# Optimization experiments

Hardware: AMD Instinct MI355X
Metric: run time of the kernel (lower is better)

Reference implementation:

```python
import jax, jax.numpy as jnp
from jax import lax

D_MODEL = 1024
BATCH = 2
SEQ = 16384
DEPTH = 4

GRID_W = 64
CTX_LEN = 256
N_MIXERS = 3
N_LRU = (DEPTH + 2) // 3
N_MLSTM = (DEPTH + 1) // 3
N_RWKV = DEPTH // 3

LRU_WIDTH = 1280
LRU_BLOCKS = 10
LRU_BS = LRU_WIDTH // LRU_BLOCKS
LRU_C = 8.0
CONV_W = 4

MLSTM_HEADS = 8
MLSTM_DK = 128
MLSTM_DV = 256
MLSTM_QK = MLSTM_HEADS * MLSTM_DK
MLSTM_WIDTH = MLSTM_HEADS * MLSTM_DV
MLSTM_CHUNK = 64

RWKV_HEAD = 64
RWKV_WIDTH = D_MODEL
RWKV_HEADS = RWKV_WIDTH // RWKV_HEAD
DECAY_RANK = 64
ICL_RANK = 64
GN_EPS = 64e-5
NORM_EPS = 1e-6


def rmsnorm(x, g):
    xf = x.astype(jnp.float32)
    y = xf * lax.rsqrt(jnp.mean(xf * xf, axis=-1, keepdims=True) + NORM_EPS)
    return (y * g.astype(jnp.float32)).astype(x.dtype)


def ada_params(cond, w, b):
    m = jax.nn.silu(cond) @ w + b
    return jnp.split(m, 3, axis=-1)


def centred_dwconv(u, w, b):
    k = w.shape[0]
    left = k // 2
    t = u.shape[1]
    up = jnp.pad(u, ((0, 0), (left, k - 1 - left), (0, 0)))
    out = b
    for j in range(k):
        out = out + up[:, j:j + t] * w[j]
    return out


def rglru_coeffs(u, gate_w, gate_b, lam):
    bsz, t, e = u.shape
    uf = u.astype(jnp.float32)
    ub = uf.reshape(bsz, t, LRU_BLOCKS, LRU_BS)
    gates = jnp.einsum('btnj,dgnjk->dgbtnk', ub, gate_w.astype(jnp.float32)).reshape(2, 2, bsz, t, e)
    gates = jax.nn.sigmoid(gates + gate_b[:, :, None, None, :].astype(jnp.float32))
    r, i = gates[:, 0], gates[:, 1]
    log_a = -LRU_C * jax.nn.softplus(-lam.astype(jnp.float32))[:, None, None, :] * r
    a = jnp.exp(log_a)
    b = jnp.sqrt(-jnp.expm1(2.0 * log_a)) * (i * uf[None])
    return a, b


def linear_scan(a, b, h0, reverse):
    def step(h, ab):
        h = ab[0] * h + ab[1]
        return h, h
    h_last, hs = lax.scan(step, h0, (jnp.moveaxis(a, 1, 0), jnp.moveaxis(b, 1, 0)), reverse=reverse)
    return jnp.moveaxis(hs, 0, 1), h_last


def rglru_bidir(a, b, h0):
    hf, lf = linear_scan(a[0], b[0], h0[0], False)
    hb, lb = linear_scan(a[1], b[1], h0[1], True)
    return hf + hb, jnp.stack([lf, lb])


def lru_mixer(hc, hx, w_in, conv_w, conv_b, gate_w, gate_b, lam, w_out, with_ctx):
    def coeffs(h):
        u, z = jnp.split(h @ w_in, 2, axis=-1)
        a, b = rglru_coeffs(centred_dwconv(u, conv_w, conv_b), gate_w, gate_b, lam)
        return a, b, z
    ac, bc, zc = coeffs(hc)
    h0 = jnp.zeros((2, hc.shape[0], LRU_WIDTH), jnp.float32)
    yc, state_c = rglru_bidir(ac, bc, h0)
    ax, bx, zx = coeffs(hx)
    yx, _ = rglru_bidir(ax, bx, state_c)
    out_x = (yx.astype(hx.dtype) * jax.nn.silu(zx)) @ w_out
    out_c = ((yc.astype(hc.dtype) * jax.nn.silu(zc)) @ w_out) if with_ctx else None
    return out_c, out_x


def mlstm_proj(h, w_in, gate_b):
    bsz, t, _ = h.shape
    splits = [MLSTM_QK, 2 * MLSTM_QK, 2 * MLSTM_QK + MLSTM_WIDTH, 2 * MLSTM_QK + 2 * MLSTM_WIDTH]
    q, k, v, z, g = jnp.split(h @ w_in, splits, axis=-1)
    heads = lambda y, d: y.reshape(bsz, t, MLSTM_HEADS, d).transpose(0, 2, 1, 3).astype(jnp.float32)
    q = heads(q, MLSTM_DK)
    k = heads(k, MLSTM_DK) * (MLSTM_DK ** -0.5)
    v = heads(v, MLSTM_DV)
    g = g.reshape(bsz, t, 2, 2, MLSTM_HEADS).astype(jnp.float32) + gate_b.astype(jnp.float32)
    g = g.transpose(2, 3, 0, 4, 1)
    log_i = g[:, 0]
    log_f = jax.nn.log_sigmoid(g[:, 1])
    return q, k, v, z, log_i, log_f


def mlstm_chunk_scan(q, k, v, log_i, log_f, state):
    bsz, nh, t, _ = q.shape
    L = MLSTM_CHUNK
    nc = t // L
    chunks = lambda y: jnp.moveaxis(y.reshape(bsz, nh, nc, L, *y.shape[3:]), 2, 0)
    causal = jnp.tril(jnp.ones((L, L), dtype=bool))

    def step(carry, inp):
        C, n, m = carry
        qc, kc, vc, ic, fc = inp
        bcum = jnp.cumsum(fc, axis=-1)
        logw = jnp.where(causal, bcum[..., :, None] - bcum[..., None, :] + ic[..., None, :], -jnp.inf)
        g = bcum + m[..., None]
        m_t = jnp.maximum(g, jnp.max(logw, axis=-1))
        s = jnp.einsum('bhtd,bhsd->bhts', qc, kc) * jnp.exp(logw - m_t[..., None])
        inter = jnp.exp(g - m_t)
        num = jnp.einsum('bhts,bhsv->bhtv', s, vc) + inter[..., None] * jnp.einsum('bhtd,bhdv->bhtv', qc, C)
        den = jnp.sum(s, axis=-1) + inter * jnp.einsum('bhtd,bhd->bht', qc, n)
        h = num / jnp.maximum(jnp.abs(den), jnp.exp(-m_t))[..., None]
        m_new = m_t[..., -1]
        wgt = jnp.exp(bcum[..., -1:] - bcum + ic - m_new[..., None])
        decay = jnp.exp(bcum[..., -1] + m - m_new)
        C = decay[..., None, None] * C + jnp.einsum('bhs,bhsd,bhsv->bhdv', wgt, kc, vc)
        n = decay[..., None] * n + jnp.einsum('bhs,bhsd->bhd', wgt, kc)
        return (C, n, m_new), h

    state, hs = lax.scan(step, state, (chunks(q), chunks(k), chunks(v), chunks(log_i), chunks(log_f)))
    return jnp.moveaxis(hs, 0, 2).reshape(bsz, nh, t, -1), state


def mlstm_bidir(q, k, v, log_i, log_f, states):
    flip = lambda y: jnp.flip(y, axis=2)
    hf, sf = mlstm_chunk_scan(q, k, v, log_i[0], log_f[0], states[0])
    hb, sb = mlstm_chunk_scan(flip(q), flip(k), flip(v), flip(log_i[1]), flip(log_f[1]), states[1])
    return hf + flip(hb), (sf, sb)


def mlstm_zero_state(bsz):
    return (jnp.zeros((bsz, MLSTM_HEADS, MLSTM_DK, MLSTM_DV), jnp.float32),
            jnp.zeros((bsz, MLSTM_HEADS, MLSTM_DK), jnp.float32),
            jnp.zeros((bsz, MLSTM_HEADS), jnp.float32))


def mlstm_mixer(hc, hx, w_in, gate_b, norm_g, w_out, with_ctx):
    def finish(hsum, z):
        bsz, _, t, _ = hsum.shape
        hn = hsum * lax.rsqrt(jnp.mean(hsum * hsum, axis=-1, keepdims=True) + NORM_EPS)
        hn = hn.transpose(0, 2, 1, 3).reshape(bsz, t, MLSTM_WIDTH) * norm_g
        return (hn.astype(z.dtype) * jax.nn.silu(z)) @ w_out
    qc, kc, vc, zc, ic, fc = mlstm_proj(hc, w_in, gate_b)
    zero = mlstm_zero_state(hc.shape[0])
    hcs, states_c = mlstm_bidir(qc, kc, vc, ic, fc, (zero, zero))
    qx, kx, vx, zx, ix, fx = mlstm_proj(hx, w_in, gate_b)
    hxs, _ = mlstm_bidir(qx, kx, vx, ix, fx, states_c)
    return (finish(hcs, zc) if with_ctx else None), finish(hxs, zx)


def shift_grid(h, rows):
    bsz, t, d = h.shape
    q = d // 4
    g = h.reshape(bsz, rows, GRID_W, d)
    left = jnp.pad(g[:, :, :-1, :q], ((0, 0), (0, 0), (1, 0), (0, 0)))
    right = jnp.pad(g[:, :, 1:, q:2 * q], ((0, 0), (0, 0), (0, 1), (0, 0)))
    up = jnp.pad(g[:, :-1, :, 2 * q:3 * q], ((0, 0), (1, 0), (0, 0), (0, 0)))
    down = jnp.pad(g[:, 1:, :, 3 * q:], ((0, 0), (0, 1), (0, 0), (0, 0)))
    return jnp.concatenate([left, right, up, down], axis=-1).reshape(bsz, t, d)


def shift_seq(h):
    half = h.shape[-1] // 2
    prev = jnp.pad(h[:, :-1, :half], ((0, 0), (1, 0), (0, 0)))
    nxt = jnp.pad(h[:, 1:, half:], ((0, 0), (0, 1), (0, 0)))
    return jnp.concatenate([prev, nxt], axis=-1)


def rwkv7_prep(h, shifted, mu, w_rkvz, w0, w1, w2, a0, a1, a2, k_k, k_a):
    hd = lambda y: y.reshape(*y.shape[:-1], RWKV_HEADS, RWKV_HEAD).astype(jnp.float32)
    xs = h[None] + (shifted - h)[None] * mu[:, None, None, :]
    r, k, v, z = jnp.einsum('gbtd,gde->gbte', xs[:4], w_rkvz)
    w_pre = w0[:, None, None, :] + jnp.einsum('xbtr,xre->xbte', jnp.tanh(jnp.einsum('btd,xdr->xbtr', xs[4], w1)), w2)
    decay = jnp.exp(-jnp.exp(-jax.nn.softplus(-w_pre.astype(jnp.float32)) - 0.5))
    a = jax.nn.sigmoid(a0[:, None, None, :] + jnp.einsum('xbtr,xre->xbte', jnp.einsum('btd,xdr->xbtr', xs[5], a1), a2))
    kk = hd(k * k_k)
    kk = kk / jnp.maximum(jnp.sqrt(jnp.sum(kk * kk, axis=-1, keepdims=True)), 1e-12)
    k_dir = k[None] * (1.0 + (a - 1.0) * k_a)
    return hd(r), hd(decay), kk, hd(a), hd(k_dir), hd(v), z


def rwkv7_scan(r, w, kk, a, k, v, s0, reverse):
    tm = lambda y: jnp.moveaxis(y, 1, 0)
    def step(s, inp):
        r_t, w_t, kk_t, a_t, k_t, v_t = inp
        s = (s * w_t[..., None, :]
             - jnp.einsum('bhvk,bhk->bhv', s, kk_t)[..., None] * (kk_t * a_t)[..., None, :]
             + v_t[..., :, None] * k_t[..., None, :])
        return s, jnp.einsum('bhvk,bhk->bhv', s, r_t)
    s_last, ys = lax.scan(step, s0, tuple(tm(y) for y in (r, w, kk, a, k, v)), reverse=reverse)
    return jnp.moveaxis(ys, 0, 1), s_last


def rwkv7_mixer(hc, hx, rows, mu, w_rkvz, w0, w1, w2, a0, a1, a2, k_k, k_a, r_k, ln_g, ln_b, w_out, with_ctx):
    def run(h, shifted, states):
        r, w, kk, a, k, v, z = rwkv7_prep(h, shifted, mu, w_rkvz, w0, w1, w2, a0, a1, a2, k_k, k_a)
        yf, sf = rwkv7_scan(r, w[0], kk, a[0], k[0], v, states[0], False)
        yb, sb = rwkv7_scan(r, w[1], kk, a[1], k[1], v, states[1], True)
        return (yf + yb, r, k, v, z), jnp.stack([sf, sb])

    def finish(y, r, k, v, z):
        mean = jnp.mean(y, axis=-1, keepdims=True)
        var = jnp.mean(jnp.square(y - mean), axis=-1, keepdims=True)
        y = ((y - mean) * lax.rsqrt(var + GN_EPS) * ln_g.reshape(RWKV_HEADS, RWKV_HEAD)
             + ln_b.reshape(RWKV_HEADS, RWKV_HEAD))
        bonus = jnp.sum(r[None] * k * r_k.reshape(RWKV_HEADS, RWKV_HEAD), axis=(0, -1))[..., None] * v
        y = (y + bonus).reshape(z.shape)
        return (y.astype(z.dtype) * jax.nn.silu(z)) @ w_out

    s0 = jnp.zeros((2, hc.shape[0], RWKV_HEADS, RWKV_HEAD, RWKV_HEAD), jnp.float32)
    parts_c, states_c = run(hc, shift_seq(hc), s0)
    parts_x, _ = run(hx, shift_grid(hx, rows), states_c)
    return (finish(*parts_c) if with_ctx else None), finish(*parts_x)


def setup_inputs(seed: int = 0) -> dict:
    key = jax.random.key(seed)
    ks = iter(jax.random.split(key, 40))
# ... rest of the reference not shown
```

## Files before the change

kernel.hip:

```cpp
#include <hip/hip_runtime.h>
#include <hip/hip_bf16.h>
#include <hip/hip_cooperative_groups.h>
#include <cstdio>
#include <cstring>
#include <type_traits>
namespace cg = cooperative_groups;

#ifndef DUP
#define DUP 0
#endif
#ifndef MEGA
#define MEGA 1
#endif

typedef unsigned short bfr;
using bf16x8 = __attribute__((ext_vector_type(8))) short;
using f32x4 = __attribute__((ext_vector_type(4))) float;

#define R_ 33280
#define BT_ 16640
#define NCH_ 260

#define OFF_XC 0ull
#define OFF_MOD 2097152ull
// ... 436 lines not shown
  float4 xv = *(float4*)(xr + n); float4 gg = *(const float4*)(g + n);
  xv.x += gg.x * v[0]; xv.y += gg.y * v[1]; xv.z += gg.z * v[2]; xv.w += gg.w * v[3]; *(float4*)(xr + n) = xv; } };
struct F_MlIn { char* ACT; __device__ __forceinline__ void operator()(int row, int n, f32x4 v) const {
  if (n < 4096) store4b((bfr*)(ACT + A_QKV) + (size_t)row * 4096 + n, v);
  else if (n < 4128) *(float4*)((float*)(ACT + A_GATE) + (size_t)row * 32 + (n - 4096)) = float4{v[0], v[1], v[2], v[3]}; } };
struct F_MlZ { char* ACT; const float* ng; __device__ __forceinline__ void operator()(int row, int n, f32x4 v) const {
  bfr* hp = (bfr*)(ACT + A_HS) + (size_t)row * 2048 + n; uint2 u = *(const uint2*)hp; float rs = ((const float*)(ACT + A_RSTD))[(size_t)row * 8 + (n >> 8)];
  float4 g4 = *(const float4*)(ng + n); f32x4 o;
  o[0] = blo(u.x) * rs * g4.x * siluf(v[0]); o[1] = bhi(u.x) * rs * g4.y * siluf(v[1]); o[2] = blo(u.y) * rs * g4.z * siluf(v[2]); o[3] = bhi(u.y) * rs * g4.w * siluf(v[3]);
  store4b(hp, o); } };
struct F_R7In { char* ACT; __device__ __forceinline__ void operator()(int row, int n, f32x4 v) const {
  if (n < 4096) store4b((bfr*)(ACT + A_RKVZ) + (size_t)row * 4096 + n, v);
  else if (n < 4224) { f32x4 t;
#pragma unroll
    for (int q = 0; q < 4; q++) t[q] = tanhf(v[q]);
    store4b((bfr*)(ACT + A_WM) + (size_t)row * 128 + (n - 4096), t); }
  else store4b((bfr*)(ACT + A_AM) + (size_t)row * 128 + (n - 4224), v); } };

template <class G> __device__ __forceinline__ void gemm_phase(const P& p, const Ctx& c, char* smem) {
  const int total = 130 * G::NT;
  for (int it = blockIdx.x; it < total; it += gridDim.x) gemm_tile<G>(p, c, it / G::NT, it % G::NT, smem);
}

__device__ __forceinline__ void ph_pre(const P& p, char* smem) {
  float* sm = (float*)smem; const int tid = ltid();
  const int nprep = prep_count(0), ngemv = 192, ncopy = 4160;
  if (blockIdx.x == 0) for (int i = tid; i < 5120; i += 512) p.CL[i] = 8.f * softplusf(-p.lru_lam[i]);
  for (int it = blockIdx.x; it < nprep + ngemv + ncopy; it += gridDim.x) {
    if (it < nprep) { prep_item(p, 0, it, sm); continue; }
    int i2 = it - nprep;
    if (i2 < ngemv) {
      int l = i2 / 48, cgp = i2 % 48;
      for (int i = tid; i < 3072; i += 512) { int cnd = i >> 10, k = i & 1023; float v = cnd == 0 ? p.c[k] : cnd == 1 ? p.c[1024 + k] : p.c_ctx[k]; sm[i] = siluf(v); }
      __syncthreads();
      int kq = tid >> 6, col = cgp * 64 + (tid & 63); const float* w = p.mod_w + (size_t)l * 1024 * 3072 + col;
      float a0 = 0.f, a1 = 0.f, a2 = 0.f;
      for (int k = kq * 128; k < kq * 128 + 128; k++) { float wv = w[(size_t)k * 3072]; a0 += sm[k] * wv; a1 += sm[1024 + k] * wv; a2 += sm[2048 + k] * wv; }
      float* red = sm + 3072; red[tid * 3] = a0; red[tid * 3 + 1] = a1; red[tid * 3 + 2] = a2;
      __syncthreads();
      if (tid < 64) { float bias = p.mod_b[(size_t)l * 3072 + col];
        for (int cnd = 0; cnd < 3; cnd++) { float s = bias; for (int q = 0; q < 8; q++) s += red[(q * 64 + tid) * 3 + cnd]; p.MOD[(size_t)(l * 3 + cnd) * 3072 + col] = s; } }
      __syncthreads();
      continue;
    }
    i2 -= ngemv;
    for (int q = 0; q < 4; q++) { int idx = i2 * 2048 + q * 512 + tid; int row = idx >> 8, c4 = idx & 255; int b = row / BT_, o = row - b * BT_;
// ... 99 lines not shown
}
__device__ __forceinline__ void ph_ml_stat(const P& p) {
  const bfr* HS = (const bfr*)(p.ACT + A_HS); float* RS = (float*)(p.ACT + A_RSTD);
  const int lane = ltid() & 63, wid = ltid() >> 6;
  for (int it = blockIdx.x; it < 4160; it += gridDim.x) {
    int row = it * 8 + wid; const bfr* hp = HS + (size_t)row * 2048 + lane * 32; float ss = 0.f;
#pragma unroll
    for (int i = 0; i < 4; i++) { uint4 u = *(const uint4*)(hp + i * 8); float a;
      a = blo(u.x); ss += a * a; a = bhi(u.x); ss += a * a; a = blo(u.y); ss += a * a; a = bhi(u.y); ss += a * a;
      a = blo(u.z); ss += a * a; a = bhi(u.z); ss += a * a; a = blo(u.w); ss += a * a; a = bhi(u.w); ss += a * a; }
    ss += __shfl_xor(ss, 1); ss += __shfl_xor(ss, 2); ss += __shfl_xor(ss, 4);
    if ((lane & 7) == 0) RS[(size_t)row * 8 + (lane >> 3)] = rsqrtf(ss * (1.f / 256.f) + 1e-6f);
  }
}
__device__ __forceinline__ void ph_r7_fin(const P& p, int j) {
  bfr* Y = (bfr*)(p.ACT + A_Y); const bfr* RK = (const bfr*)(p.ACT + A_RKVZ); const float* BON = (const float*)(p.ACT + A_BON);
  const float* lg = p.r7_ln_g + (size_t)j * 1024; const float* lb = p.r7_ln_b + (size_t)j * 1024;
  const int lane = ltid() & 63, wid = ltid() >> 6;
  for (int it = blockIdx.x; it < 4160; it += gridDim.x) {
    int row = it * 8 + wid, ch = lane * 16, hd = lane >> 2;
    float y[16], v[16], z[16];
#pragma unroll
    for (int i = 0; i < 2; i++) {
      uint4 u = *(const uint4*)(Y + (size_t)row * 1024 + ch + i * 8);
      y[i * 8 + 0] = blo(u.x); y[i * 8 + 1] = bhi(u.x); y[i * 8 + 2] = blo(u.y); y[i * 8 + 3] = bhi(u.y); y[i * 8 + 4] = blo(u.z); y[i * 8 + 5] = bhi(u.z); y[i * 8 + 6] = blo(u.w); y[i * 8 + 7] = bhi(u.w);
      u = *(const uint4*)(RK + (size_t)row * 4096 + 2048 + ch + i * 8);
      v[i * 8 + 0] = blo(u.x); v[i * 8 + 1] = bhi(u.x); v[i * 8 + 2] = blo(u.y); v[i * 8 + 3] = bhi(u.y); v[i * 8 + 4] = blo(u.z); v[i * 8 + 5] = bhi(u.z); v[i * 8 + 6] = blo(u.w); v[i * 8 + 7] = bhi(u.w);
      u = *(const uint4*)(RK + (size_t)row * 4096 + 3072 + ch + i * 8);
      z[i * 8 + 0] = blo(u.x); z[i * 8 + 1] = bhi(u.x); z[i * 8 + 2] = blo(u.y); z[i * 8 + 3] = bhi(u.y); z[i * 8 + 4] = blo(u.z); z[i * 8 + 5] = bhi(u.z); z[i * 8 + 6] = blo(u.w); z[i * 8 + 7] = bhi(u.w);
    }
    float s = 0.f;
#pragma unroll
    for (int e = 0; e < 16; e++) s += y[e];
    s += __shfl_xor(s, 1); s += __shfl_xor(s, 2); float mean = s * (1.f / 64.f);
    float q = 0.f;
#pragma unroll
    for (int e = 0; e < 16; e++) { float dlt = y[e] - mean; q += dlt * dlt; }
    q += __shfl_xor(q, 1); q += __shfl_xor(q, 2); float rs = rsqrtf(q * (1.f / 64.f) + 64e-5f);
    float bon = BON[(size_t)row * 16 + hd] + BON[(size_t)(R_ + row) * 16 + hd];
    float o[16];
#pragma unroll
    for (int e = 0; e < 16; e++) { float yn = (y[e] - mean) * rs * lg[ch + e] + lb[ch + e]; o[e] = (yn + bon * v[e]) * siluf(z[e]); }
#pragma unroll
    for (int i = 0; i < 2; i++)
      *(uint4*)(Y + (size_t)row * 1024 + ch + i * 8) = uint4{pk2(o[i * 8], o[i * 8 + 1]), pk2(o[i * 8 + 2], o[i * 8 + 3]), pk2(o[i * 8 + 4], o[i * 8 + 5]), pk2(o[i * 8 + 6], o[i * 8 + 7])};
  }
}

// ... 25 lines not shown
#define ML_ST(i_, PQ, PK) { int idx = tid + 256 * (i_), rho = idx >> 4, c8 = idx & 15; *(uint4*)(sQ + rho * QS + c8 * 8) = PQ; *(uint4*)(sK + rho * QS + c8 * 8) = PK; }
#define ML_COMMIT() { ML_ST(0, pq0, pk0) ML_ST(1, pq1, pk1) ML_ST(2, pq2, pk2) ML_ST(3, pq3, pk3) \
      if (tid < 128) { int rho = tid >> 1, vb = (tid & 1) * 8; \
        sVT[(vb + 0) * VS + rho] = (bfr)(pv.x & 0xffff); sVT[(vb + 1) * VS + rho] = (bfr)(pv.x >> 16); \
        sVT[(vb + 2) * VS + rho] = (bfr)(pv.y & 0xffff); sVT[(vb + 3) * VS + rho] = (bfr)(pv.y >> 16); \
        sVT[(vb + 4) * VS + rho] = (bfr)(pv.z & 0xffff); sVT[(vb + 5) * VS + rho] = (bfr)(pv.z >> 16); \
        sVT[(vb + 6) * VS + rho] = (bfr)(pv.w & 0xffff); sVT[(vb + 7) * VS + rho] = (bfr)(pv.w >> 16); } }
    ML_ISSUE(0)
    __syncthreads();
    for (int s = 0; s < NCH_; s++) {
      const int r0 = ML_ROW0(s);
      ML_COMMIT()
      float mxl, decay;
      {
        int rho = d ? 63 - lane : lane;
        float gi = pgi + gbias[(d * 2 + 0) * 8 + hh], gf = pgf + gbias[(d * 2 + 1) * 8 + hh];
        float fc = fminf(gf, 0.f) - __logf(1.f + __expf(-fabsf(gf)));
        float bc = fc;
        for (int o = 1; o < 64; o <<= 1) { float t = __shfl_up(bc, o); if (lane >= o) bc += t; }
        float e = gi - bc, pm = e;
        for (int o = 1; o < 64; o <<= 1) { float t = __shfl_up(pm, o); if (lane >= o) pm = fmaxf(pm, t); }
        float pml = __shfl(pm, 63), bcl = __shfl(bc, 63);
        mxl = fmaxf(mcur, pml); decay = __expf(mcur - mxl);
        if (w == 0) { sEs[rho] = e; sCt[rho] = -fmaxf(mcur, pm); sBc[rho] = bc; sWg[rho] = __expf(e - mxl); }
        pml = bcl + mxl;
        bcl = mcur; mcur = pml; pml = bcl;
        mxl = pml;
      }
      const float mold = mxl;
      __syncthreads();
      const int rt = 16 * w + l15;
      bfr* hp = HS + (size_t)(r0 + rt) * 2048 + hh * 256 + sl * 16 + 4 * q4;
      bool first; { int rc = (r0 - b * BT_) >> 6; if (d == 0) { int sp = rc < 4 ? 3 - rc : 263 - rc; first = s < sp; } else first = s < rc; }
      unsigned long long uu = 0ull;
      if (!first) uu = __hip_atomic_load((unsigned long long*)hp, __ATOMIC_RELAXED, __HIP_MEMORY_SCOPE_AGENT);
      if (s + 1 < NCH_) ML_ISSUE(s + 1)
      bf16x8 qf[4];
#pragma unroll
      for (int ks = 0; ks < 4; ks++) qf[ks] = *(const bf16x8*)(sQ + (16 * w + l15) * QS + ks * 32 + q4 * 8);
      f32x4 sacc[4];
#pragma unroll
      for (int a = 0; a < 4; a++) { sacc[a] = f32x4{0.f, 0.f, 0.f, 0.f};
#pragma unroll
        for (int ks = 0; ks < 4; ks++) { bf16x8 kf = *(const bf16x8*)(sK + (16 * a + l15) * QS + ks * 32 + q4 * 8); sacc[a] = __builtin_amdgcn_mfma_f32_16x16x32_bf16(kf, qf[ks], sacc[a], 0, 0, 0); } }
      const float ctt = sCt[rt]; float densum = 0.f;
#pragma unroll
      for (int a = 0; a < 4; a++)
#pragma unroll
        for (int jj = 0; jj < 4; jj++) { int rs_ = 16 * a + 4 * q4 + jj; bool valid = d == 0 ? rs_ <= rt : rs_ >= rt;
          float wv = valid ? __expf(ctt + sEs[rs_]) : 0.f; float sv = sacc[a][jj] * wv; sacc[a][jj] = sv; densum += sv; }
      densum += __shfl_xor(densum, 16); densum += __shfl_xor(densum, 32);
      bf16x8 sf[2], vf[2];
#pragma unroll
      for (int ks = 0; ks < 2; ks++) {
#pragma unroll
        for (int jj = 0; jj < 4; jj++) { sf[ks][jj] = (short)f2b(sacc[2 * ks][jj]); sf[ks][4 + jj] = (short)f2b(sacc[2 * ks + 1][jj]); }
        uint2 v0 = *(const uint2*)(sVT + l15 * VS + 32 * ks + 4 * q4), v1 = *(const uint2*)(sVT + l15 * VS + 32 * ks + 16 + 4 * q4);
        uint4 vv = uint4{v0.x, v0.y, v1.x, v1.y}; vf[ks] = *(bf16x8*)&vv;
      }
      f32x4 num = f32x4{0.f, 0.f, 0.f, 0.f}, numC = f32x4{0.f, 0.f, 0.f, 0.f};
#pragma unroll
      for (int ks = 0; ks < 2; ks++) num = __builtin_amdgcn_mfma_f32_16x16x32_bf16(vf[ks], sf[ks], num, 0, 0, 0);
#pragma unroll
      for (int ks = 0; ks < 4; ks++) { bf16x8 cf = *(const bf16x8*)(sCT + l15 * QS + ks * 32 + q4 * 8); numC = __builtin_amdgcn_mfma_f32_16x16x32_bf16(cf, qf[ks], numC, 0, 0, 0); }
      float qn = 0.f;
#pragma unroll
      for (int i = 0; i < 4; i++) { uint4 u = *(const uint4*)(sQ + rt * QS + 32 * q4 + i * 8); const float* nn = sN + 32 * q4 + i * 8;
        qn += blo(u.x) * nn[0] + bhi(u.x) * nn[1] + blo(u.y) * nn[2] + bhi(u.y) * nn[3] + blo(u.z) * nn[4] + bhi(u.z) * nn[5] + blo(u.w) * nn[6] + bhi(u.w) * nn[7]; }
      qn += __shfl_xor(qn, 16); qn += __shfl_xor(qn, 32);
      {
        float inter = __expf(mold + ctt); float den = densum + inter * qn; float dn = fmaxf(fabsf(den), __expf(ctt - sBc[rt])); float inv = __builtin_amdgcn_rcpf(dn);
        f32x4 hv;
#pragma unroll
// ... 49 lines not shown
  for (int ks = 0; ks < 2; ks++) { const int kb = 2 * ks + (q4 >> 1);
    const bool ok = MODE == 1 ? ((kb == 0 && tj == 1) || (kb == 2 && tj == 3)) : (kb < 2 && tj >= 2);
    bf16x8 a = *(const bf16x8*)(X + (16 * ti + l15) * CS + 32 * ks + 8 * q4); bf16x8 bz = bf16x8{0, 0, 0, 0, 0, 0, 0, 0};
    if (ok) bz = *(const bf16x8*)(YT + (16 * tj + l15) * CS + 32 * ks + 8 * q4);
    acc = __builtin_amdgcn_mfma_f32_16x16x32_bf16(a, bz, acc, 0, 0, 0); }
  return acc;
}
__device__ __forceinline__ void st_row(bfr* dst, int r0, int c, f32x4 v) {
#pragma unroll
  for (int jj = 0; jj < 4; jj++) dst[(r0 + jj) * CS + c] = f2b(v[jj]); }
__device__ __forceinline__ void st_tr(bfr* dst, int r0, int c, f32x4 v) { store4b(dst + c * CS + r0, v); }
__device__ __forceinline__ f32x4 ld_row(const bfr* src, int r0, int c) { f32x4 v;
#pragma unroll
  for (int jj = 0; jj < 4; jj++) v[jj] = b2f(src[(r0 + jj) * CS + c]);
  return v; }
__device__ __forceinline__ f32x4 ld_tr(const bfr* src, int r0, int c) { uint2 u = *(const uint2*)(src + c * CS + r0); return f32x4{blo(u.x), bhi(u.x), blo(u.y), bhi(u.y)}; }

__device__ __forceinline__ void ph_r7_ca(const P& p, int j, int win, char* smem) {
  float* LW = (float*)(smem + 7 * 9216); float* AT = (float*)(smem + 9 * 9216); float* WL = (float*)(smem + 14 * 9216);
  const bfr* RK = (const bfr*)(p.ACT + A_RKVZ); const bfr* WMb = (const bfr*)(p.ACT + A_WM); const bfr* AMb = (const bfr*)(p.ACT + A_AM);
  float* BON = (float*)(p.ACT + A_BON); bfr* WB = p.H;
  const float* kkp = p.r7_k_k + (size_t)j * 1024; const float* kap = p.r7_k_a + (size_t)j * 1024; const float* rkp = p.r7_r_k + (size_t)j * 1024;
  const int tid = ltid(), lane = tid & 63, w = tid >> 6, l15 = lane & 15, q4 = lane >> 4, ti = w >> 1, tj0 = (w & 1) * 2;
  const int c0 = win * 65;
  for (int it = blockIdx.x; it < 4160; it += gridDim.x) {
    const int chain = it / 65, cl = it - chain * 65, c = c0 + cl, d = chain & 1, b = chain >> 5, h = (chain >> 1) & 15;
    {
      const int rowA = rowmap(d, b, 64 * c + 16 * ti + l15);
      const float* w0 = p.r7_w0 + (size_t)(j * 2 + d) * 1024 + h * 64; const float* a0 = p.r7_a0 + (size_t)(j * 2 + d) * 1024 + h * 64;
#pragma unroll
      for (int tt = 0; tt < 2; tt++) { const int tj = tj0 + tt; f32x4 aw = f32x4{0.f, 0.f, 0.f, 0.f}, aa = aw;
#pragma unroll
        for (int ks = 0; ks < 2; ks++) {
          bf16x8 xw = *(const bf16x8*)(WMb + (size_t)rowA * 128 + d * 64 + 32 * ks + 8 * q4), xa = *(const bf16x8*)(AMb + (size_t)rowA * 128 + d * 64 + 32 * ks + 8 * q4);
          bf16x8 yw = *(const bf16x8*)(p.W + WR_UP + d * 65536 + (size_t)(h * 64 + 16 * tj + l15) * 64 + 32 * ks + 8 * q4);
          bf16x8 ya = *(const bf16x8*)(p.W + WR_UP + (2 + d) * 65536 + (size_t)(h * 64 + 16 * tj + l15) * 64 + 32 * ks + 8 * q4);
          aw = __builtin_amdgcn_mfma_f32_16x16x32_bf16(xw, yw, aw, 0, 0, 0); aa = __builtin_amdgcn_mfma_f32_16x16x32_bf16(xa, ya, aa, 0, 0, 0); }
        const int ch = 16 * tj + l15; const float w0v = w0[ch], a0v = a0[ch];
#pragma unroll
        for (int jj = 0; jj < 4; jj++) { const int tau = 16 * ti + 4 * q4 + jj; LW[tau * 64 + ch] = -0.6065306597126334f * sigm(w0v + aw[jj]); AT[tau * 64 + ch] = sigm(a0v + aa[jj]); }
      }
    }
    __syncthreads();
    if (tid < 64) { float acc = 0.f;
#pragma unroll 8
      for (int t = 0; t < 64; t++) { acc += LW[t * 64 + tid]; LW[t * 64 + tid] = acc; } }
    __syncthreads();
    {
      const int tau = tid >> 3, sc = tid & 7, col = h * 64 + sc * 8; const int row = rowmap(d, b, 64 * c + tau);
// ... 67 lines not shown
      for (int tt = 0; tt < 2; tt++) { const int tj = tj0 + tt, r0 = 16 * ti + 4 * q4, cc = 16 * tj + l15; st_row(CSLOT(13), r0, cc, cmm_mask<1>(CSLOT(2), CSLOT(8), ti, tj, l15, q4)); }
      __syncthreads();
#pragma unroll
      for (int tt = 0; tt < 2; tt++) { const int tj = tj0 + tt, r0 = 16 * ti + 4 * q4, cc = 16 * tj + l15;
        f32x4 v = ld_row(CSLOT(2), r0, cc) - cmm(CSLOT(13), CSLOT(12), ti, tj, l15, q4); st_row(CSLOT(0), r0, cc, v); st_tr(CSLOT(1), r0, cc, v); }
      __syncthreads();
#pragma unroll
      for (int tt = 0; tt < 2; tt++) { const int tj = tj0 + tt, r0 = 16 * ti + 4 * q4, cc = 16 * tj + l15; st_row(CSLOT(13), r0, cc, cmm_mask<2>(CSLOT(0), CSLOT(8), ti, tj, l15, q4)); }
      __syncthreads();
#pragma unroll
      for (int tt = 0; tt < 2; tt++) { const int tj = tj0 + tt, r0 = 16 * ti + 4 * q4, cc = 16 * tj + l15;
        f32x4 v = ld_row(CSLOT(0), r0, cc) - cmm(CSLOT(13), CSLOT(1), ti, tj, l15, q4);
#pragma unroll
        for (int jj = 0; jj < 4; jj++) if (r0 + jj == cc) v[jj] -= 1.f;
        st_row(CSLOT(2), r0, cc, v); }
      __syncthreads();
    }
#pragma unroll
    for (int tt = 0; tt < 2; tt++) { const int tj = tj0 + tt, r0 = 16 * ti + 4 * q4, cc = 16 * tj + l15;
      f32x4 g = cmm(CSLOT(10), CSLOT(2), ti, tj, l15, q4) + ld_row(CSLOT(10), r0, cc); st_row(CSLOT(12), r0, cc, g);
      f32x4 hh = cmm(CSLOT(5), CSLOT(2), ti, tj, l15, q4) + ld_row(CSLOT(5), r0, cc); st_row(CSLOT(13), r0, cc, hh); }
    __syncthreads();
    {
      bfr* out = WB + (size_t)(chain * 65 + cl) * 16384;
#pragma unroll
      for (int tt = 0; tt < 2; tt++) { const int tj = tj0 + tt, r0 = 16 * ti + 4 * q4, cc = 16 * tj + l15;
        f32x4 v = ld_tr(CSLOT(3), r0, cc) - cmm(CSLOT(4), CSLOT(12), ti, tj, l15, q4);
        store4b(out + cc * 64 + r0, v);
        v = ld_tr(CSLOT(11), r0, cc) - cmm(CSLOT(9), CSLOT(12), ti, tj, l15, q4);
        store4b(out + 4096 + cc * 64 + r0, v);
        v = -cmm(CSLOT(4), CSLOT(13), ti, tj, l15, q4);
#pragma unroll
        for (int jj = 0; jj < 4; jj++) if (r0 + jj == cc) v[jj] += WL[cc];
        store4b(out + 8192 + cc * 64 + r0, v);
        v = ld_tr(CSLOT(6), r0, cc) - cmm(CSLOT(9), CSLOT(13), ti, tj, l15, q4);
        store4b(out + 12288 + cc * 64 + r0, v);
      }
    }
    __syncthreads();
  }
}

__device__ __forceinline__ void ph_r7_cb(const P& p, int win, int d, char* smem) {
  bfr* Sh = (bfr*)smem; bfr* Sl = Sh + 2 * 16 * CS; bfr* VT = Sl + 2 * 16 * CS;
  const bfr* WB = p.H; const bfr* RK = (const bfr*)(p.ACT + A_RKVZ); bfr* Y = (bfr*)(p.ACT + A_Y); bfr* SST = (bfr*)(p.ACT + A_SST);
  const int tid = ltid(), lane = tid & 63, w = tid >> 6, l15 = lane & 15, q4 = lane >> 4;
  const int c0 = win * 65;
  for (int it = blockIdx.x; it < 128; it += gridDim.x) {
    const int b = it >> 6, h = (it >> 2) & 15, rg = it & 3, chain = (b * 16 + h) * 2 + d;
    bfr* sst = SST + (size_t)(chain * 4 + rg) * 2048;
    __syncthreads();
    if (tid < 256) { const int hl = tid >> 7, e = tid & 127, rr = e >> 3, c8 = e & 7; uint4 v = uint4{0u, 0u, 0u, 0u};
      if (win > 0) v = *(const uint4*)(sst + hl * 1024 + rr * 64 + c8 * 8);
      *(uint4*)((hl ? Sl : Sh) + rr * CS + c8 * 8) = v; }
    const int vtau = tid >> 3, vp = tid & 7;
    { const int row = rowmap(d, b, 64 * c0 + vtau); unsigned vv = *(const unsigned*)(RK + (size_t)row * 4096 + 2048 + h * 64 + rg * 16 + 2 * vp);
      VT[(2 * vp) * CS + vtau] = (bfr)(vv & 0xffff); VT[(2 * vp + 1) * CS + vtau] = (bfr)(vv >> 16); }
    const bfr* bbase = WB + (size_t)(chain * 65) * 16384 + (w < 4 ? 8192 + (16 * w + l15) * 64 : (16 * (w - 4) + l15) * 64) + 8 * q4;
    bf16x8 rb1[4][2], rb2[4][2]; unsigned rv[4]; uint2 ry[4];
#define CB_FIRST(c_) ({ const int rc_ = d == 0 ? (c_) : ((c_) < 4 ? 3 - (c_) : 263 - (c_)); const int cb_ = rc_ < 4 ? 3 - rc_ : 263 - rc_; d == 0 ? (win <= cb_ / 65) : (win < rc_ / 65); })
#define CB_LOAD(u_, s_) { const int ss_ = (s_) < 65 ? (s_) : 64; const bfr* bp_ = bbase + (size_t)ss_ * 16384; \
      rb1[u_][0] = *(const bf16x8*)bp_; rb1[u_][1] = *(const bf16x8*)(bp_ + 32); rb2[u_][0] = *(const bf16x8*)(bp_ + 4096); rb2[u_][1] = *(const bf16x8*)(bp_ + 4096 + 32); \
      const int sv_ = ss_ + 1 < 65 ? ss_ + 1 : 64; const int rowv_ = rowmap(d, b, 64 * (c0 + sv_) + vtau); \
      rv[u_] = *(const unsigned*)(RK + (size_t)rowv_ * 4096 + 2048 + h * 64 + rg * 16 + 2 * vp); \
      ry[u_] = uint2{0u, 0u}; if (w >= 4 && !CB_FIRST(c0 + ss_)) { const int rowy_ = rowmap(d, b, 64 * (c0 + ss_) + 16 * (w - 4) + l15); ry[u_] = *(const uint2*)(Y + (size_t)rowy_ * 1024 + h * 64 + rg * 16 + 4 * q4); } }
    CB_LOAD(0, 0) CB_LOAD(1, 1) CB_LOAD(2, 2) CB_LOAD(3, 3)
    __syncthreads();
    for (int g = 0; g < 17; g++) {
#pragma unroll
      for (int u = 0; u < 4; u++) {
        const int s = 4 * g + u;
        if (s < 65) {
          const int cur = s & 1, nxt = cur ^ 1, c = c0 + s;
          bf16x8 sh[2], sl[2], vt[2];
#pragma unroll
          for (int ks = 0; ks < 2; ks++) { sh[ks] = *(const bf16x8*)(Sh + (cur * 16 + l15) * CS + 32 * ks + 8 * q4); sl[ks] = *(const bf16x8*)(Sl + (cur * 16 + l15) * CS + 32 * ks + 8 * q4);
            vt[ks] = *(const bf16x8*)(VT + (cur * 16 + l15) * CS + 32 * ks + 8 * q4); }
          f32x4 a1 = f32x4{0.f, 0.f, 0.f, 0.f}, a2 = a1;
#pragma unroll
          for (int ks = 0; ks < 2; ks++) { a1 = __builtin_amdgcn_mfma_f32_16x16x32_bf16(sh[ks], rb1[u][ks], a1, 0, 0, 0); a2 = __builtin_amdgcn_mfma_f32_16x16x32_bf16(vt[ks], rb2[u][ks], a2, 0, 0, 0); }
#pragma unroll
          for (int ks = 0; ks < 2; ks++) a1 = __builtin_amdgcn_mfma_f32_16x16x32_bf16(sl[ks], rb1[u][ks], a1, 0, 0, 0);
          a1 = a1 + a2;
          if (w < 4) {
#pragma unroll
            for (int jj = 0; jj < 4; jj++) { const bfr hi = f2b(a1[jj]); Sh[(nxt * 16 + 4 * q4 + jj) * CS + 16 * w + l15] = hi; Sl[(nxt * 16 + 4 * q4 + jj) * CS + 16 * w + l15] = f2b(a1[jj] - b2f(hi)); }
          } else {
            const int rowy = rowmap(d, b, 64 * c + 16 * (w - 4) + l15);
            a1[0] += blo(ry[u].x); a1[1] += bhi(ry[u].x); a1[2] += blo(ry[u].y); a1[3] += bhi(ry[u].y);
            store4b(Y + (size_t)rowy * 1024 + h * 64 + rg * 16 + 4 * q4, a1);
          }
          if (s + 1 < 65) { VT[(nxt * 16 + 2 * vp) * CS + vtau] = (bfr)(rv[u] & 0xffff); VT[(nxt * 16 + 2 * vp + 1) * CS + vtau] = (bfr)(rv[u] >> 16); }
          if (s + 4 < 65) CB_LOAD(u, s + 4)
          __syncthreads();
        }
      }
    }
    if (tid < 256) { const int hl = tid >> 7, e = tid & 127, rr = e >> 3, c8 = e & 7; *(uint4*)(sst + hl * 1024 + rr * 64 + c8 * 8) = *(const uint4*)((hl ? Sl : Sh) + (16 + rr) * CS + c8 * 8); }
  }
}

__device__ __forceinline__ void run_phase(const P& p, int ph, int layer, int d, char* smem) {
  Ctx c; c.layer = layer; c.j = layer / 3; c.d = d; c.wc = layer < 3 ? 1 : 0;
  switch (ph) {
    case PH_PRE: ph_pre(p, smem); break;
    case PH_NORM: ph_norm(p, layer, smem); break;
    case PH_LRU_IN: big_gemm(smem, p.H, p.W, 2560, 1024, F_LruIn{p.ACT}); break;
    case PH_LRU_CONV: ph_lru_conv(p, c.j); break;
    case PH_LRU_GATE: gemm_phase<G_LruGate>(p, c, smem); break;
    case PH_LRU_S1: ph_lru_s1(p, d); break;
    case PH_LRU_S2: ph_lru_s2(p); break;
    case PH_LRU_S3: ph_lru_s3(p, d); break;
    case PH_LRU_OUT: big_gemm(smem, (const bfr*)(p.ACT + A_Z), p.W + WL_OUT, 1024, 1280, F_Resid{p.Xx, p.Xc, p.MOD + (size_t)layer * 3 * 3072, c.wc}); break;
    case PH_ML_IN: big_gemm(smem, p.H, p.W, 4352, 1024, F_MlIn{p.ACT}); break;
    case PH_ML_SCAN: ph_ml_scan(p, c.j, smem); break;
    case PH_ML_STAT: ph_ml_stat(p); break;
    case PH_ML_Z: big_gemm(smem, p.H, p.W + WM_Z, 2048, 1024, F_MlZ{p.ACT, p.ml_norm_g + (size_t)c.j * 2048}); break;
    case PH_ML_OUT: big_gemm(smem, (const bfr*)(p.ACT + A_HS), p.W + WM_OUT, 1024, 2048, F_Resid{p.Xx, p.Xc, p.MOD + (size_t)layer * 3 * 3072, c.wc}); break;
    case PH_R7_IN: big_gemm(smem, p.H, p.W, 4352, 2048, F_R7In{p.ACT}); break;
    case PH_R7_SHIFT: ph_r7_shift(p); break;
    case PH_R7_CA: ph_r7_ca(p, c.j, d, smem); break;
    case PH_R7_CB: ph_r7_cb(p, d >> 1, d & 1, smem); break;
    case PH_R7_FIN: ph_r7_fin(p, c.j); break;
    case PH_R7_OUT: big_gemm(smem, (const bfr*)(p.ACT + A_Y), p.W + WR_OUT, 1024, 1024, F_Resid{p.Xx, p.Xc, p.MOD + (size_t)layer * 3 * 3072, c.wc}); break;
    case PH_FINAL: ph_final(p); break;
  }
}


#define XB_TMO      128
#define XB_XCNT(j)  (256  + 64 * (j))
#define XB_XSUB(j)  (1280 + 64 * (j))
#define XB_XGEN(j)  (2304 + 64 * (j))
#define XB_TOP      3328
#define XB_TOPGEN   3392
#define XCD_BAR_WORDS 3456
#define XB_SPIN_CAP (1u << 18)
#define OFF_BAR 527000064ull
#define OFF_CL (OFF_BAR + 16384ull)
__device__ __forceinline__ unsigned xb_ld(unsigned* p)              { return __hip_atomic_load(p, __ATOMIC_RELAXED, __HIP_MEMORY_SCOPE_AGENT); }
__device__ __forceinline__ unsigned xb_add(unsigned* p, unsigned v) { return __hip_atomic_fetch_add(p, v, __ATOMIC_RELAXED, __HIP_MEMORY_SCOPE_AGENT); }
__device__ __forceinline__ unsigned xb_xcc_id() { return (unsigned)__builtin_amdgcn_s_getreg((3 << 11) | 20) & 0xFu; }
#define XB_SPIN(cond, bar) do { unsigned _sp = 0; while (cond) { __builtin_amdgcn_s_sleep(1); \
    if ((++_sp & 255u) == 0u) { if (xb_ld(&(bar)[XB_TMO])) break; if (_sp > XB_SPIN_CAP) { atomicAdd(&(bar)[XB_TMO], 1u); break; } } } } while (0)
struct XcdBarrier { unsigned* bar; unsigned x; volatile __attribute__((address_space(3))) unsigned* st; };
// ... 62 lines not shown
    if (si + 1 < p.nsched) { if (si == 0) grid.sync(); else xcd_barrier(xb); }
  }
}
#endif

extern "C" void kernel_launch(void* const* d_in, const int* in_sizes, int n_in, void* d_out, int out_size, void* d_ws, size_t ws_size, hipStream_t stream) {
  P p; memset(&p, 0, sizeof(p));
  const float** f = (const float**)&p;
  for (int i = 0; i < 33; i++) f[i] = (const float*)d_in[i];
  char* ws = (char*)d_ws;
  p.Xx = (float*)d_out; p.Xc = (float*)(ws + OFF_XC); p.MOD = (float*)(ws + OFF_MOD); p.W = (bfr*)(ws + OFF_W); p.H = (bfr*)(ws + OFF_H); p.ACT = ws + OFF_ACT; p.bar = (unsigned*)(ws + OFF_BAR); p.CL = (float*)(ws + OFF_CL);
  int n = 0;
  auto add = [&](int ph, int layer, int d) { p.sched[n * 3] = ph; p.sched[n * 3 + 1] = layer; p.sched[n * 3 + 2] = d; n++; };
  add(PH_PRE, 0, 0);
  if (DUP & 4) add(PH_PRE, 0, 0);
  for (int l = 0; l < 4; l++) {
    add(PH_NORM, l, 0); if (DUP & 4) add(PH_NORM, l, 0);
    int kind = l % 3;
    const bool dg = DUP & 1, ds = DUP & 2;
    if (kind == 0) { add(PH_LRU_IN, l, 0); if (dg) add(PH_LRU_IN, l, 0); add(PH_LRU_CONV, l, 0); if (DUP & 4) add(PH_LRU_CONV, l, 0);
      for (int d = 0; d < 2; d++) { add(PH_LRU_GATE, l, d); if (dg) add(PH_LRU_GATE, l, d); add(PH_LRU_S1, l, d); if (DUP & 8) add(PH_LRU_S1, l, d); add(PH_LRU_S2, l, d); if (DUP & 16) add(PH_LRU_S2, l, d); add(PH_LRU_S3, l, d); }
      add(PH_LRU_OUT, l, 0); }
    else if (kind == 1) { add(PH_ML_IN, l, 0); if (dg) add(PH_ML_IN, l, 0); add(PH_ML_SCAN, l, 0); if (ds) add(PH_ML_SCAN, l, 0); add(PH_ML_STAT, l, 0); if (DUP & 4) add(PH_ML_STAT, l, 0); add(PH_ML_Z, l, 0); add(PH_ML_OUT, l, 0); }
    else { add(PH_R7_SHIFT, l, 0); add(PH_R7_IN, l, 0); if (dg) add(PH_R7_IN, l, 0); for (int wi = 0; wi < 4; wi++) { add(PH_R7_CA, l, wi); if (ds) add(PH_R7_CA, l, wi); add(PH_R7_CB, l, wi * 2); add(PH_R7_CB, l, wi * 2 + 1); } add(PH_R7_FIN, l, 0); add(PH_R7_OUT, l, 0); }
  }
  add(PH_FINAL, 0, 0);
  p.nsched = n;
  if (ws_size < WS_NEED) fprintf(stderr, "workspace too small: %zu < %llu\n", ws_size, (unsigned long long)WS_NEED);
#if MEGA
  static int grid_blocks = 0;
  if (!grid_blocks) { int dev = 0, cus = 0, per = 0; hipGetDevice(&dev); hipDeviceGetAttribute(&cus, hipDeviceAttributeMultiprocessorCount, dev);
    hipFuncSetAttribute((const void*)mega_kernel, hipFuncAttributeMaxDynamicSharedMemorySize, SMEM_BYTES);
    hipOccupancyMaxActiveBlocksPerMultiprocessor(&per, mega_kernel, 512, SMEM_BYTES); if (per > 1) per = 1; if (per < 1) per = 1; grid_blocks = cus * per; }
  hipMemsetAsync(ws + OFF_BAR, 0, XCD_BAR_WORDS * 4, stream);
  void* args[] = {&p};
  hipError_t e = hipLaunchCooperativeKernel((void*)mega_kernel, dim3(grid_blocks), dim3(512), args, SMEM_BYTES, stream);
  if (e != hipSuccess) fprintf(stderr, "cooperative launch failed: %s (grid %d)\n", hipGetErrorString(e), grid_blocks);
#else
  static int once = 0; if (!once) { once = 1; hipFuncSetAttribute((const void*)phase_kernel, hipFuncAttributeMaxDynamicSharedMemorySize, SMEM_BYTES); }
  for (int si = 0; si < n; si++) phase_kernel<<<256, 512, SMEM_BYTES, stream>>>(p, si);
#endif
}
```

Baseline: 8.399 ms.

## Restructure RWKV7 chunk scan into ten windows with both directions per phase

The RWKV7 chunked scan is re-split from 4 windows of 65 chunks into 10 windows of 26 chunks. The CB phase now handles both directions in one launch phase, writing the backward result to a separate Y2 buffer that the finalize pass sums, instead of running separate per-direction phases and accumulating into Y. This removes a grid barrier per window and doubles the work items per CB phase for better occupancy, but adds more CA/CB phases overall. The mLSTM weight computation also precomputes exp(e) so each score weight is one multiply instead of an exp per element, with e clamped at 80 to avoid overflow.

Result: faster. 8.149 ms (-3.0%).

```diff
diff --git a/kernel.hip b/kernel.hip
--- a/kernel.hip
+++ b/kernel.hip
@@ -482,6 +482,7 @@
   for (int it = blockIdx.x; it < total; it += gridDim.x) gemm_tile<G>(p, c, it / G::NT, it % G::NT, smem);
 }
 
+#define R7_Y2 ((bfr*)p.H + (size_t)64 * 26 * 16384)
 __device__ __forceinline__ void ph_pre(const P& p, char* smem) {
   float* sm = (float*)smem; const int tid = ltid();
   const int nprep = prep_count(0), ngemv = 192, ncopy = 4160;
@@ -627,8 +628,8 @@
     float y[16], v[16], z[16];
 #pragma unroll
     for (int i = 0; i < 2; i++) {
-      uint4 u = *(const uint4*)(Y + (size_t)row * 1024 + ch + i * 8);
-      y[i * 8 + 0] = blo(u.x); y[i * 8 + 1] = bhi(u.x); y[i * 8 + 2] = blo(u.y); y[i * 8 + 3] = bhi(u.y); y[i * 8 + 4] = blo(u.z); y[i * 8 + 5] = bhi(u.z); y[i * 8 + 6] = blo(u.w); y[i * 8 + 7] = bhi(u.w);
+      uint4 u = *(const uint4*)(Y + (size_t)row * 1024 + ch + i * 8); const uint4 u2 = *(const uint4*)(R7_Y2 + (size_t)row * 1024 + ch + i * 8);
+      y[i * 8 + 0] = blo(u.x) + blo(u2.x); y[i * 8 + 1] = bhi(u.x) + bhi(u2.x); y[i * 8 + 2] = blo(u.y) + blo(u2.y); y[i * 8 + 3] = bhi(u.y) + bhi(u2.y); y[i * 8 + 4] = blo(u.z) + blo(u2.z); y[i * 8 + 5] = bhi(u.z) + bhi(u2.z); y[i * 8 + 6] = blo(u.w) + blo(u2.w); y[i * 8 + 7] = bhi(u.w) + bhi(u2.w);
       u = *(const uint4*)(RK + (size_t)row * 4096 + 2048 + ch + i * 8);
       v[i * 8 + 0] = blo(u.x); v[i * 8 + 1] = bhi(u.x); v[i * 8 + 2] = blo(u.y); v[i * 8 + 3] = bhi(u.y); v[i * 8 + 4] = blo(u.z); v[i * 8 + 5] = bhi(u.z); v[i * 8 + 6] = blo(u.w); v[i * 8 + 7] = bhi(u.w);
       u = *(const uint4*)(RK + (size_t)row * 4096 + 3072 + ch + i * 8);
@@ -700,7 +701,7 @@
         for (int o = 1; o < 64; o <<= 1) { float t = __shfl_up(pm, o); if (lane >= o) pm = fmaxf(pm, t); }
         float pml = __shfl(pm, 63), bcl = __shfl(bc, 63);
         mxl = fmaxf(mcur, pml); decay = __expf(mcur - mxl);
-        if (w == 0) { sEs[rho] = e; sCt[rho] = -fmaxf(mcur, pm); sBc[rho] = bc; sWg[rho] = __expf(e - mxl); }
+        if (w == 0) { sEs[rho] = __expf(fminf(e, 80.f)); sCt[rho] = -fmaxf(mcur, pm); sBc[rho] = bc; sWg[rho] = __expf(e - mxl); }
         pml = bcl + mxl;
         bcl = mcur; mcur = pml; pml = bcl;
         mxl = pml;
@@ -721,12 +722,12 @@
       for (int a = 0; a < 4; a++) { sacc[a] = f32x4{0.f, 0.f, 0.f, 0.f};
 #pragma unroll
         for (int ks = 0; ks < 4; ks++) { bf16x8 kf = *(const bf16x8*)(sK + (16 * a + l15) * QS + ks * 32 + q4 * 8); sacc[a] = __builtin_amdgcn_mfma_f32_16x16x32_bf16(kf, qf[ks], sacc[a], 0, 0, 0); } }
-      const float ctt = sCt[rt]; float densum = 0.f;
-#pragma unroll
-      for (int a = 0; a < 4; a++)
+      const float ctt = sCt[rt]; const float ect = __expf(ctt); float densum = 0.f;
+#pragma unroll
+      for (int a = 0; a < 4; a++) { const float4 ex4 = *(const float4*)(sEs + 16 * a + 4 * q4); const float exv[4] = {ex4.x, ex4.y, ex4.z, ex4.w};
 #pragma unroll
         for (int jj = 0; jj < 4; jj++) { int rs_ = 16 * a + 4 * q4 + jj; bool valid = d == 0 ? rs_ <= rt : rs_ >= rt;
-          float wv = valid ? __expf(ctt + sEs[rs_]) : 0.f; float sv = sacc[a][jj] * wv; sacc[a][jj] = sv; densum += sv; }
+          float wv = valid ? ect * exv[jj] : 0.f; float sv = sacc[a][jj] * wv; sacc[a][jj] = sv; densum += sv; } }
       densum += __shfl_xor(densum, 16); densum += __shfl_xor(densum, 32);
       bf16x8 sf[2], vf[2];
 #pragma unroll
@@ -822,9 +823,9 @@
   float* BON = (float*)(p.ACT + A_BON); bfr* WB = p.H;
   const float* kkp = p.r7_k_k + (size_t)j * 1024; const float* kap = p.r7_k_a + (size_t)j * 1024; const float* rkp = p.r7_r_k + (size_t)j * 1024;
   const int tid = ltid(), lane = tid & 63, w = tid >> 6, l15 = lane & 15, q4 = lane >> 4, ti = w >> 1, tj0 = (w & 1) * 2;
-  const int c0 = win * 65;
-  for (int it = blockIdx.x; it < 4160; it += gridDim.x) {
-    const int chain = it / 65, cl = it - chain * 65, c = c0 + cl, d = chain & 1, b = chain >> 5, h = (chain >> 1) & 15;
+  const int c0 = win * 26;
+  for (int it = blockIdx.x; it < 1664; it += gridDim.x) {
+    const int chain = it / 26, cl = it - chain * 26, c = c0 + cl, d = chain & 1, b = chain >> 5, h = (chain >> 1) & 15;
     {
       const int rowA = rowmap(d, b, 64 * c + 16 * ti + l15);
       const float* w0 = p.r7_w0 + (size_t)(j * 2 + d) * 1024 + h * 64; const float* a0 = p.r7_a0 + (size_t)(j * 2 + d) * 1024 + h * 64;
@@ -938,7 +939,7 @@
       f32x4 hh = cmm(CSLOT(5), CSLOT(2), ti, tj, l15, q4) + ld_row(CSLOT(5), r0, cc); st_row(CSLOT(13), r0, cc, hh); }
     __syncthreads();
     {
-      bfr* out = WB + (size_t)(chain * 65 + cl) * 16384;
+      bfr* out = WB + (size_t)(chain * 26 + cl) * 16384;
 #pragma unroll
       for (int tt = 0; tt < 2; tt++) { const int tj = tj0 + tt, r0 = 16 * ti + 4 * q4, cc = 16 * tj + l15;
         f32x4 v = ld_tr(CSLOT(3), r0, cc) - cmm(CSLOT(4), CSLOT(12), ti, tj, l15, q4);
@@ -957,13 +958,14 @@
   }
 }
 
-__device__ __forceinline__ void ph_r7_cb(const P& p, int win, int d, char* smem) {
+__device__ __forceinline__ void ph_r7_cb(const P& p, int win, char* smem) {
   bfr* Sh = (bfr*)smem; bfr* Sl = Sh + 2 * 16 * CS; bfr* VT = Sl + 2 * 16 * CS;
-  const bfr* WB = p.H; const bfr* RK = (const bfr*)(p.ACT + A_RKVZ); bfr* Y = (bfr*)(p.ACT + A_Y); bfr* SST = (bfr*)(p.ACT + A_SST);
+  const bfr* WB = p.H; const bfr* RK = (const bfr*)(p.ACT + A_RKVZ); bfr* SST = (bfr*)(p.ACT + A_SST);
   const int tid = ltid(), lane = tid & 63, w = tid >> 6, l15 = lane & 15, q4 = lane >> 4;
-  const int c0 = win * 65;
-  for (int it = blockIdx.x; it < 128; it += gridDim.x) {
-    const int b = it >> 6, h = (it >> 2) & 15, rg = it & 3, chain = (b * 16 + h) * 2 + d;
+  const int c0 = win * 26;
+  for (int it = blockIdx.x; it < 256; it += gridDim.x) {
+    const int d = it & 1, b = it >> 7, h = (it >> 3) & 15, rg = (it >> 1) & 3, chain = (b * 16 + h) * 2 + d;
+    bfr* Y = d ? R7_Y2 : (bfr*)(p.ACT + A_Y);
     bfr* sst = SST + (size_t)(chain * 4 + rg) * 2048;
     __syncthreads();
     if (tid < 256) { const int hl = tid >> 7, e = tid & 127, rr = e >> 3, c8 = e & 7; uint4 v = uint4{0u, 0u, 0u, 0u};
@@ -972,21 +974,19 @@
     const int vtau = tid >> 3, vp = tid & 7;
     { const int row = rowmap(d, b, 64 * c0 + vtau); unsigned vv = *(const unsigned*)(RK + (size_t)row * 4096 + 2048 + h * 64 + rg * 16 + 2 * vp);
       VT[(2 * vp) * CS + vtau] = (bfr)(vv & 0xffff); VT[(2 * vp + 1) * CS + vtau] = (bfr)(vv >> 16); }
-    const bfr* bbase = WB + (size_t)(chain * 65) * 16384 + (w < 4 ? 8192 + (16 * w + l15) * 64 : (16 * (w - 4) + l15) * 64) + 8 * q4;
-    bf16x8 rb1[4][2], rb2[4][2]; unsigned rv[4]; uint2 ry[4];
-#define CB_FIRST(c_) ({ const int rc_ = d == 0 ? (c_) : ((c_) < 4 ? 3 - (c_) : 263 - (c_)); const int cb_ = rc_ < 4 ? 3 - rc_ : 263 - rc_; d == 0 ? (win <= cb_ / 65) : (win < rc_ / 65); })
-#define CB_LOAD(u_, s_) { const int ss_ = (s_) < 65 ? (s_) : 64; const bfr* bp_ = bbase + (size_t)ss_ * 16384; \
+    const bfr* bbase = WB + (size_t)(chain * 26) * 16384 + (w < 4 ? 8192 + (16 * w + l15) * 64 : (16 * (w - 4) + l15) * 64) + 8 * q4;
+    bf16x8 rb1[4][2], rb2[4][2]; unsigned rv[4];
+#define CB_LOAD(u_, s_) { const int ss_ = (s_) < 26 ? (s_) : 25; const bfr* bp_ = bbase + (size_t)ss_ * 16384; \
       rb1[u_][0] = *(const bf16x8*)bp_; rb1[u_][1] = *(const bf16x8*)(bp_ + 32); rb2[u_][0] = *(const bf16x8*)(bp_ + 4096); rb2[u_][1] = *(const bf16x8*)(bp_ + 4096 + 32); \
-      const int sv_ = ss_ + 1 < 65 ? ss_ + 1 : 64; const int rowv_ = rowmap(d, b, 64 * (c0 + sv_) + vtau); \
-      rv[u_] = *(const unsigned*)(RK + (size_t)rowv_ * 4096 + 2048 + h * 64 + rg * 16 + 2 * vp); \
-      ry[u_] = uint2{0u, 0u}; if (w >= 4 && !CB_FIRST(c0 + ss_)) { const int rowy_ = rowmap(d, b, 64 * (c0 + ss_) + 16 * (w - 4) + l15); ry[u_] = *(const uint2*)(Y + (size_t)rowy_ * 1024 + h * 64 + rg * 16 + 4 * q4); } }
+      const int sv_ = ss_ + 1 < 26 ? ss_ + 1 : 25; const int rowv_ = rowmap(d, b, 64 * (c0 + sv_) + vtau); \
+      rv[u_] = *(const unsigned*)(RK + (size_t)rowv_ * 4096 + 2048 + h * 64 + rg * 16 + 2 * vp); }
     CB_LOAD(0, 0) CB_LOAD(1, 1) CB_LOAD(2, 2) CB_LOAD(3, 3)
     __syncthreads();
-    for (int g = 0; g < 17; g++) {
+    for (int g = 0; g < 7; g++) {
 #pragma unroll
       for (int u = 0; u < 4; u++) {
         const int s = 4 * g + u;
-        if (s < 65) {
+        if (s < 26) {
           const int cur = s & 1, nxt = cur ^ 1, c = c0 + s;
           bf16x8 sh[2], sl[2], vt[2];
 #pragma unroll
@@ -1003,16 +1003,15 @@
             for (int jj = 0; jj < 4; jj++) { const bfr hi = f2b(a1[jj]); Sh[(nxt * 16 + 4 * q4 + jj) * CS + 16 * w + l15] = hi; Sl[(nxt * 16 + 4 * q4 + jj) * CS + 16 * w + l15] = f2b(a1[jj] - b2f(hi)); }
           } else {
             const int rowy = rowmap(d, b, 64 * c + 16 * (w - 4) + l15);
-            a1[0] += blo(ry[u].x); a1[1] += bhi(ry[u].x); a1[2] += blo(ry[u].y); a1[3] += bhi(ry[u].y);
             store4b(Y + (size_t)rowy * 1024 + h * 64 + rg * 16 + 4 * q4, a1);
           }
-          if (s + 1 < 65) { VT[(nxt * 16 + 2 * vp) * CS + vtau] = (bfr)(rv[u] & 0xffff); VT[(nxt * 16 + 2 * vp + 1) * CS + vtau] = (bfr)(rv[u] >> 16); }
-          if (s + 4 < 65) CB_LOAD(u, s + 4)
+          if (s + 1 < 26) { VT[(nxt * 16 + 2 * vp) * CS + vtau] = (bfr)(rv[u] & 0xffff); VT[(nxt * 16 + 2 * vp + 1) * CS + vtau] = (bfr)(rv[u] >> 16); }
+          if (s + 4 < 26) CB_LOAD(u, s + 4)
           __syncthreads();
         }
       }
     }
-    if (tid < 256) { const int hl = tid >> 7, e = tid & 127, rr = e >> 3, c8 = e & 7; *(uint4*)(sst + hl * 1024 + rr * 64 + c8 * 8) = *(const uint4*)((hl ? Sl : Sh) + (16 + rr) * CS + c8 * 8); }
+    if (tid < 256) { const int hl = tid >> 7, e = tid & 127, rr = e >> 3, c8 = e & 7; *(uint4*)(sst + hl * 1024 + rr * 64 + c8 * 8) = *(const uint4*)((hl ? Sl : Sh) + rr * CS + c8 * 8); }
   }
 }
 
@@ -1036,7 +1035,7 @@
     case PH_R7_IN: big_gemm(smem, p.H, p.W, 4352, 2048, F_R7In{p.ACT}); break;
     case PH_R7_SHIFT: ph_r7_shift(p); break;
     case PH_R7_CA: ph_r7_ca(p, c.j, d, smem); break;
-    case PH_R7_CB: ph_r7_cb(p, d >> 1, d & 1, smem); break;
+    case PH_R7_CB: ph_r7_cb(p, d, smem); break;
     case PH_R7_FIN: ph_r7_fin(p, c.j); break;
     case PH_R7_OUT: big_gemm(smem, (const bfr*)(p.ACT + A_Y), p.W + WR_OUT, 1024, 1024, F_Resid{p.Xx, p.Xc, p.MOD + (size_t)layer * 3 * 3072, c.wc}); break;
     case PH_FINAL: ph_final(p); break;
@@ -1145,7 +1144,7 @@
       for (int d = 0; d < 2; d++) { add(PH_LRU_GATE, l, d); if (dg) add(PH_LRU_GATE, l, d); add(PH_LRU_S1, l, d); if (DUP & 8) add(PH_LRU_S1, l, d); add(PH_LRU_S2, l, d); if (DUP & 16) add(PH_LRU_S2, l, d); add(PH_LRU_S3, l, d); }
       add(PH_LRU_OUT, l, 0); }
     else if (kind == 1) { add(PH_ML_IN, l, 0); if (dg) add(PH_ML_IN, l, 0); add(PH_ML_SCAN, l, 0); if (ds) add(PH_ML_SCAN, l, 0); add(PH_ML_STAT, l, 0); if (DUP & 4) add(PH_ML_STAT, l, 0); add(PH_ML_Z, l, 0); add(PH_ML_OUT, l, 0); }
-    else { add(PH_R7_SHIFT, l, 0); add(PH_R7_IN, l, 0); if (dg) add(PH_R7_IN, l, 0); for (int wi = 0; wi < 4; wi++) { add(PH_R7_CA, l, wi); if (ds) add(PH_R7_CA, l, wi); add(PH_R7_CB, l, wi * 2); add(PH_R7_CB, l, wi * 2 + 1); } add(PH_R7_FIN, l, 0); add(PH_R7_OUT, l, 0); }
+    else { add(PH_R7_SHIFT, l, 0); add(PH_R7_IN, l, 0); if (dg) add(PH_R7_IN, l, 0); for (int wi = 0; wi < 10; wi++) { add(PH_R7_CA, l, wi); if (DUP & 32) add(PH_R7_CA, l, wi); add(PH_R7_CB, l, wi); } add(PH_R7_FIN, l, 0); add(PH_R7_OUT, l, 0); }
   }
   add(PH_FINAL, 0, 0);
   p.nsched = n;
```
